# Optimization experiments

Measured on AMD Instinct MI355X. Metric: run time of the kernel, lower is better.

## Reference

```python
import jax, jax.numpy as jnp
from jax import lax
import numpy as np

D_MODEL = 1024
BATCH = 16
SEQ = 2048
DEPTH = 2

GRID_W = 64
CTX_LEN = 256
HEAD_DIM = 64
ROPE_THETA = 10000.0
NORM_EPS = 1e-6
Q_BLOCK = 128

A_HEADS = 8
A_KV_HEADS = 2
A_Q_W = A_HEADS * HEAD_DIM
A_KV_W = A_KV_HEADS * HEAD_DIM
B_HEADS = 8
B_Q_LORA = 384
B_KV_LORA = 256
B_NOPE = 64
B_ROPE = 32
B_V = 64
C_HEADS = 8
C_W = C_HEADS * HEAD_DIM
C_DECAY_LORA = 64
C_AAA_LORA = 64
C_GATE_LORA = 128
C_GN_EPS = 64e-5
D_HEADS = 8
D_W = D_HEADS * HEAD_DIM
NA_ROWS = 8
NA_COLS = 16

N_BRANCH = 4
BRANCH_W = 512
D_FF = 4 * D_MODEL

A_IN = A_Q_W + 2 * A_KV_W
B_IN = B_Q_LORA + B_KV_LORA + B_ROPE
C_IN = 3 * C_W + 2 * C_DECAY_LORA + 2 * C_AAA_LORA + C_GATE_LORA
D_IN = 3 * D_W
GATE_IN = N_BRANCH * D_MODEL
N_IN = A_IN + B_IN + C_IN + D_IN + GATE_IN


def _split(p, widths):
    cuts = [int(v) for v in np.cumsum(widths)[:-1]]
    return jnp.split(p, cuts, axis=-1)


def rms_norm(x, g):
    xf = x.astype(jnp.float32)
    y = xf * lax.rsqrt(jnp.mean(xf * xf, axis=-1, keepdims=True) + NORM_EPS)
    return (y * g.astype(jnp.float32)).astype(x.dtype)


def modulate(h, shift, scale):
    return h * (1 + scale) + shift


def _rope_1d(x, pos):
    half = x.shape[-1] // 2
    inv = ROPE_THETA ** (-jnp.arange(half, dtype=jnp.float32) / half)
    ang = pos.astype(jnp.float32)[:, None] * inv[None, :]
    cos = jnp.cos(ang)[None, :, None, :]
    sin = jnp.sin(ang)[None, :, None, :]
    xf = x.astype(jnp.float32)
    x1, x2 = xf[..., :half], xf[..., half:]
    return jnp.concatenate([x1 * cos - x2 * sin, x1 * sin + x2 * cos], -1).astype(x.dtype)


def rope_2d(x, rows, cols):
    h = x.shape[-1] // 2
    return jnp.concatenate([_rope_1d(x[..., :h], rows), _rope_1d(x[..., h:], cols)], -1)


def block_attention(q, k, v):
    b, tq, hk, g, d = q.shape
    nb = tq // Q_BLOCK
    kf = k.astype(jnp.float32)
    vf = v.astype(jnp.float32)
    qb = jnp.moveaxis(q.reshape(b, nb, Q_BLOCK, hk, g, d), 1, 0)
    scale = d ** -0.5

    def one_block(qi):
        s = jnp.einsum('bqkgd,bskd->bkgqs', qi.astype(jnp.float32), kf) * scale
        p = jax.nn.softmax(s, axis=-1)
        return jnp.einsum('bkgqs,bskd->bqkgd', p, vf)

    o = lax.map(one_block, qb)
    return jnp.moveaxis(o, 0, 1).reshape(b, tq, hk * g * v.shape[-1]).astype(q.dtype)


def _gqa_heads(p, q_gain, k_gain, rows, cols):
    b, t, _ = p.shape
    q, k, v = _split(p, (A_Q_W, A_KV_W, A_KV_W))
    q = rms_norm(q.reshape(b, t, A_HEADS, HEAD_DIM), q_gain)
    k = rms_norm(k.reshape(b, t, A_KV_HEADS, HEAD_DIM), k_gain)
    v = v.reshape(b, t, A_KV_HEADS, HEAD_DIM)
    if rows is not None:
        q = rope_2d(q, rows, cols)
        k = rope_2d(k, rows, cols)
    return q.reshape(b, t, A_KV_HEADS, A_HEADS // A_KV_HEADS, HEAD_DIM), k, v


def gqa_mixer(p_lat, p_ctx, q_gain, k_gain, rows, cols, with_ctx):
    ql, kl, vl = _gqa_heads(p_lat, q_gain, k_gain, rows, cols)
    qc, kc, vc = _gqa_heads(p_ctx, q_gain, k_gain, None, None)
    o_lat = block_attention(ql, jnp.concatenate([kc, kl], 1), jnp.concatenate([vc, vl], 1))
    o_ctx = block_attention(qc, kc, vc) if with_ctx else None
    return o_lat, o_ctx


def _mla_heads(p, q_gain, kv_gain, w_q_up, w_kv_up, rows, cols):
    b, t, _ = p.shape
    cq, ckv, kr = _split(p, (B_Q_LORA, B_KV_LORA, B_ROPE))
    q = (rms_norm(cq, q_gain) @ w_q_up).reshape(b, t, B_HEADS, B_NOPE + B_ROPE)
    kv = (rms_norm(ckv, kv_gain) @ w_kv_up).reshape(b, t, B_HEADS, B_NOPE + B_V)
    q_nope, q_rope = q[..., :B_NOPE], q[..., B_NOPE:]
    k_nope, v = kv[..., :B_NOPE], kv[..., B_NOPE:]
    k_rope = kr.reshape(b, t, 1, B_ROPE)
    if rows is not None:
        q_rope = rope_2d(q_rope, rows, cols)
        k_rope = rope_2d(k_rope, rows, cols)
    k = jnp.concatenate([k_nope, jnp.broadcast_to(k_rope, (b, t, B_HEADS, B_ROPE))], -1)
    q = jnp.concatenate([q_nope, q_rope], -1)
    return q[:, :, :, None, :], k, v


def mla_mixer(p_lat, p_ctx, q_gain, kv_gain, w_q_up, w_kv_up, rows, cols, with_ctx):
    ql, kl, vl = _mla_heads(p_lat, q_gain, kv_gain, w_q_up, w_kv_up, rows, cols)
    qc, kc, vc = _mla_heads(p_ctx, q_gain, kv_gain, w_q_up, w_kv_up, None, None)
    o_lat = block_attention(ql, jnp.concatenate([kc, kl], 1), jnp.concatenate([vc, vl], 1))
    o_ctx = block_attention(qc, kc, vc) if with_ctx else None
    return o_lat, o_ctx


def _rwkv_prepare(z, mu, w0, w_decay, a0, w_aaa, w_gate, k_k, k_a):
    f = lambda t: t.astype(jnp.float32)
    b, t, _ = z.shape
    zf = f(z)
    zp = jnp.pad(zf, ((0, 0), (1, 1), (0, 0)))
    zf = zf + (0.5 * (zp[:, :-2] + zp[:, 2:]) - zf) * f(mu)
    r, k, v, w_lo_f, w_lo_b, a_lo_f, a_lo_b, g_lo = _split(
        zf, (C_W, C_W, C_W, C_DECAY_LORA, C_DECAY_LORA, C_AAA_LORA, C_AAA_LORA, C_GATE_LORA))
    heads = lambda u: u.reshape(b, t, C_HEADS, HEAD_DIM)
    kk = heads(k * f(k_k))
    kk = kk / jnp.maximum(jnp.sqrt(jnp.sum(kk * kk, -1, keepdims=True)), 1e-12)
    decays, aas, ks = [], [], []
    for d, (w_lo, a_lo) in enumerate(((w_lo_f, a_lo_f), (w_lo_b, a_lo_b))):
        logw = -jax.nn.softplus(-(f(w0[d]) + jnp.tanh(w_lo) @ f(w_decay[d]))) - 0.5
        decays.append(heads(jnp.exp(-jnp.exp(logw))))
        a = jax.nn.sigmoid(f(a0[d]) + a_lo @ f(w_aaa[d]))
        aas.append(heads(a))
        ks.append(heads(k * (1 + (a - 1) * f(k_a))))
    g = jax.nn.sigmoid(g_lo) @ f(w_gate)
    return heads(r), heads(v), kk, ks, decays, aas, g


def _wkv_scan(r, w, k, v, kk, a, s0, reverse):
    def step(S, inp):
        r_t, w_t, k_t, v_t, kk_t, a_t = inp
        sa = jnp.einsum('bhvk,bhk->bhv', S, kk_t)
        S = (S * w_t[:, :, None, :] - sa[..., None] * (kk_t * a_t)[:, :, None, :]
             + v_t[..., None] * k_t[:, :, None, :])
        return S, jnp.einsum('bhvk,bhk->bhv', S, r_t)
    xs = tuple(jnp.moveaxis(u, 1, 0) for u in (r, w, k, v, kk, a))
    S, ys = lax.scan(step, s0, xs, reverse=reverse)
    return jnp.moveaxis(ys, 0, 1), S


def _rwkv_out(y, r, v, ks, g, r_k, gn_w, gn_b, dtype):
    b, t = y.shape[:2]
    mean = jnp.mean(y, -1, keepdims=True)
    var = jnp.mean(jnp.square(y - mean), -1, keepdims=True)
    yn = ((y - mean) * lax.rsqrt(var + C_GN_EPS)).reshape(b, t, C_W)
    yn = yn * gn_w.astype(jnp.float32) + gn_b.astype(jnp.float32)
    bonus = jnp.sum(r * (ks[0] + ks[1]) * r_k.astype(jnp.float32), -1, keepdims=True) * v
    return ((yn + bonus.reshape(b, t, C_W)) * g).astype(dtype)


def rwkv_mixer(z_lat, z_ctx, mu, w0, w_decay, a0, w_aaa, w_gate, k_k, k_a, r_k, gn_w, gn_b, with_ctx):
    rl, vl, kkl, ksl, wl, al, gl = _rwkv_prepare(z_lat, mu, w0, w_decay, a0, w_aaa, w_gate, k_k, k_a)
    rc, vc, kkc, ksc, wc, ac, gc = _rwkv_prepare(z_ctx, mu, w0, w_decay, a0, w_aaa, w_gate, k_k, k_a)
    s0 = jnp.zeros((z_lat.shape[0], C_HEADS, HEAD_DIM, HEAD_DIM), jnp.float32)
    y_lat, y_ctx = [], []
    for d in range(2):
        rev = d == 1
        yc, s_ctx = _wkv_scan(rc, wc[d], ksc[d], vc, kkc, ac[d], s0, rev)
        yl, _ = _wkv_scan(rl, wl[d], ksl[d], vl, kkl, al[d], s_ctx, rev)
        y_lat.append(yl)
        y_ctx.append(yc)
    o_lat = _rwkv_out(y_lat[0] + y_lat[1], rl, vl, ksl, gl, r_k, gn_w, gn_b, z_lat.dtype)
    o_ctx = _rwkv_out(y_ctx[0] + y_ctx[1], rc, vc, ksc, gc, r_k, gn_w, gn_b, z_ctx.dtype) if with_ctx else None
    return o_lat, o_ctx


def _heads(u, h):
    b, n, _ = u.shape
    return u.reshape(b, n, h, -1)


def nat_mixer(p_lat, p_ctx, rel_bias, with_ctx):
    ql, kl, vl = [_heads(u, D_HEADS) for u in _split(p_lat, (D_W, D_W, D_W))]
    qc, kc, vc = [_heads(u, D_HEADS) for u in _split(p_ctx, (D_W, D_W, D_W))]
    b, s, h, d = ql.shape
    n_rows = s // GRID_W
    kr = min(NA_ROWS, n_rows)
    n_nb = kr * NA_COLS
    scale = d ** -0.5
    kcf, vcf = kc.astype(jnp.float32), vc.astype(jnp.float32)
    qg = jnp.moveaxis(ql.reshape(b, n_rows, GRID_W, h, d), 1, 0)
    kg = kl.astype(jnp.float32).reshape(b, n_rows, GRID_W, h, d)
    vg = vl.astype(jnp.float32).reshape(b, n_rows, GRID_W, h, d)
    col = jnp.arange(GRID_W)
    col_idx = jnp.clip(col - NA_COLS // 2, 0, GRID_W - NA_COLS)[:, None] + jnp.arange(NA_COLS)[None, :]
    dcol = col_idx - col[:, None] + (NA_COLS - 1)

    def one_row(args):
        r, q_r = args
        q_r = q_r.astype(jnp.float32)
        r0 = jnp.clip(r - kr // 2, 0, n_rows - kr)
        k_nb = lax.dynamic_slice_in_dim(kg, r0, kr, axis=1)[:, :, col_idx]
        v_nb = lax.dynamic_slice_in_dim(vg, r0, kr, axis=1)[:, :, col_idx]
        drow = r0 + jnp.arange(kr) - r + (NA_ROWS - 1)
        bias = rel_bias[:, drow[None, :, None], dcol[:, None, :]].astype(jnp.float32)
        s_nb = (jnp.einsum('bqhd,brqjhd->bhqrj', q_r, k_nb) * scale + bias[None]).reshape(b, h, GRID_W, n_nb)
        s_cx = jnp.einsum('bqhd,bchd->bhqc', q_r, kcf) * scale
        pr = jax.nn.softmax(jnp.concatenate([s_nb, s_cx], -1), axis=-1)
        p_nb = pr[..., :n_nb].reshape(b, h, GRID_W, kr, NA_COLS)
        return (jnp.einsum('bhqrj,brqjhd->bqhd', p_nb, v_nb)
                + jnp.einsum('bhqc,bchd->bqhd', pr[..., n_nb:], vcf))

    o = lax.map(one_row, (jnp.arange(n_rows), qg))
    o_lat = jnp.moveaxis(o, 0, 1).reshape(b, s, h * d).astype(p_lat.dtype)
    o_ctx = block_attention(qc[:, :, :, None, :], kc, vc) if with_ctx else None
    return o_lat, o_ctx


def _merge(outs, gate_logits, w_branch, w_out):
    b, t, _ = gate_logits.shape
    gates = jax.nn.sigmoid(gate_logits).reshape(b, t, N_BRANCH, D_MODEL)
    y = gates[:, :, 0] * (outs[0] @ w_branch[0])
    for i in range(1, N_BRANCH):
# ... rest of the reference not shown
```

## Files before the change

kernel.hip:

```cpp
#include <hip/hip_runtime.h>
#include <hip/hip_cooperative_groups.h>
#include <stdint.h>
#include <cstdio>
namespace cg = cooperative_groups;

typedef unsigned short u16;
typedef __attribute__((ext_vector_type(8))) short bf16x8;
typedef __attribute__((ext_vector_type(4))) float f32x4;
typedef __attribute__((ext_vector_type(2))) float v2f;
#define DI __device__ __forceinline__

#ifndef PR_ABL
#define PR_ABL 0
#endif
constexpr int SMEM_BYTES = 73728;
constexpr int SMEM_DYN = SMEM_BYTES + 64;
constexpr int DM = 1024, TL = 2304;
constexpr int BC = 8, NCHUNK = 2, TC = BC * TL;
constexpr int NP = 4992;
constexpr int PA_Q = 0, PA_K = 512, PA_V = 640, PB_CQ = 768, PB_CKV = 1152, PB_KR = 1408;
constexpr int PC_R = 1440, PC_K = 1952, PC_V = 2464, PC_WLO = 2976, PC_ALO = 3104, PC_GLO = 3232;
constexpr int PD_Q = 3360, PD_K = 3872, PD_V = 4384;
constexpr int O_A = 0, O_B = 768, O_C = 1440, O_D = 3360;

// ... 127 lines not shown
  }
  __syncthreads();
}

__device__ void phase0(const Params& p, unsigned char* smem) {
  float* fsm = (float*)smem;
  const int tid = otid();
  const int n_conv = 2 * CONV_TILES_PER_LAYER;
  const int n_pad = 2 * 48;
  const int n_ada = 2 * 16 * 24;
  const int total = n_conv + n_pad + n_ada + 1;
  u16* wbase = (u16*)(p.ws + OFF_W);
  for (int it = blockIdx.x; it < total; it += gridDim.x) {
    if (it < n_conv) {
      int l = it / CONV_TILES_PER_LAYER, r = it - l * CONV_TILES_PER_LAYER;
      int job = 0;
      for (; job < 16; ++job) {
        int nt = (CONVTAB[job][3] >> 6) * ((CONVTAB[job][6] + 63) >> 6);
        if (r < nt) break;
        r -= nt;
      }
      const int K = CONVTAB[job][3], ld = CONVTAB[job][4], col0 = CONVTAB[job][5], ncols = CONVTAB[job][6];
      const int nkt = K >> 6;
      const int kt = r % nkt, ntile = r / nkt;
      const float* src = p.in[CONVTAB[job][0]] + (size_t)l * CONVTAB[job][1] + CONVTAB[job][2] + col0;
      u16* dst = wbase + (size_t)l * W_TOTAL + CONVTAB[job][7];
      conv_tile(src, ld, kt * 64, ntile * 64, ncols, dst, K, fsm, tid);
    } else if (it < n_conv + n_pad) {
      int r = it - n_conv;
      int l = r / 48, q = r - l * 48;
      u16* dst = wbase + (size_t)l * W_TOTAL + W_IN + (size_t)(4896 + q * 2) * 1024;
      *(uint4*)(dst + tid * 8) = make_uint4(0, 0, 0, 0);
    } else if (it < n_conv + n_pad + n_ada) {
      int r = it - n_conv - n_pad;
      int l = r / 384; r -= l * 384;
      int kc = r / 24, nb = r - kc * 24;
      for (int idx = tid; idx < 17 * 64; idx += 256) {
        int rr = idx >> 6, k = idx & 63;
        float cv = (rr < 16) ? p.in[1][rr * 1024 + kc * 64 + k] : p.in[3][kc * 64 + k];
        fsm[idx] = cv / (1.f + expf(-cv));
      }
      __syncthreads();
      const int n = nb * 256 + tid;
      float acc[17];
#pragma unroll
      for (int i = 0; i < 17; ++i) acc[i] = 0.f;
      const float* wp = p.in[4] + ((size_t)l * 1024 + kc * 64) * 6144 + n;
#pragma unroll 4
      for (int k = 0; k < 64; ++k) {
        float w = wp[(size_t)k * 6144];
#pragma unroll
        for (int i = 0; i < 17; ++i) acc[i] += fsm[i * 64 + k] * w;
      }
      float bias = (kc == 0) ? p.in[5][l * 6144 + n] : 0.f;
      float* mod = (float*)(p.ws + OFF_MOD);
#pragma unroll
      for (int i = 0; i < 17; ++i) atomicAdd(&mod[(size_t)(l * 17 + i) * 6144 + n], acc[i] + bias);
      __syncthreads();
    } else {
      float* ra = (float*)(p.ws + OFF_ROPE);
      float* rb = ra + 64 * 16 * 2;
      for (int idx = tid; idx < 64 * 16; idx += 256) {
        int pos = idx >> 4, i = idx & 15;
        float inv = powf(10000.f, -(float)i / 16.f);
        float ang = (float)pos * inv;
        ra[idx * 2] = cosf(ang); ra[idx * 2 + 1] = sinf(ang);
      }
      for (int idx = tid; idx < 64 * 8; idx += 256) {
        int pos = idx >> 3, i = idx & 7;
        float inv = powf(10000.f, -(float)i / 8.f);
        float ang = (float)pos * inv;
        rb[idx * 2] = cosf(ang); rb[idx * 2 + 1] = sinf(ang);
      }
    }
  }
}

__device__ void phase_norm(const Params& p, int chunk, int l, int which, bool latonly) {
  const int tid = otid();
  const int lane = tid & 63, wave = tid >> 6;
  const float* g = p.in[which == 0 ? 6 : 7] + l * 1024;
  const float* mod = (const float*)(p.ws + OFF_MOD) + (size_t)l * 17 * 6144;
  u16* H = (u16*)(p.ws + OFF_H);
  for (int row = blockIdx.x * 4 + wave; row < TC; row += gridDim.x * 4) {
    int j = row % TL;
    if (latonly && j < 256) continue;
    const float* src = (which == 0 && l == 0) ? xin_row(p, chunk, row) : (const float*)x1_row(p, chunk, row);
    const float* mr = mod + (size_t)mod_row(chunk, row) * 6144 + which * 3072;
    float4 v[4];
    float ss = 0.f;
#pragma unroll
    for (int i = 0; i < 4; ++i) {
      v[i] = *(const float4*)(src + i * 256 + lane * 4);
      ss += v[i].x * v[i].x + v[i].y * v[i].y + v[i].z * v[i].z + v[i].w * v[i].w;
    }
    ss = wave_sum(ss);
    float rs = rsqrtf(ss * (1.f / 1024.f) + 1e-6f);
#pragma unroll
    for (int i = 0; i < 4; ++i) {
      int c = i * 256 + lane * 4;
      float4 gg = *(const float4*)(g + c);
      float4 sh = *(const float4*)(mr + c);
      float4 sc = *(const float4*)(mr + 1024 + c);
      float a0 = v[i].x * rs * gg.x * (1.f + sc.x) + sh.x;
      float a1 = v[i].y * rs * gg.y * (1.f + sc.y) + sh.y;
      float a2 = v[i].z * rs * gg.z * (1.f + sc.z) + sh.z;
      float a3 = v[i].w * rs * gg.w * (1.f + sc.w) + sh.w;
      *(uint2*)(H + (size_t)row * 1024 + c) = make_uint2(pack2(a0, a1), pack2(a2, a3));
    }
  }
}

__device__ void phase_final(const Params& p, int chunk) {
  const int tid = otid();
  const int lane = tid & 63, wave = tid >> 6;
  const float* g = p.in[31];
  for (int r = blockIdx.x * 4 + wave; r < BC * 2048; r += gridDim.x * 4) {
    float* px = p.out + ((size_t)chunk * BC * 2048 + r) * DM;
    float4 v[4];
    float ss = 0.f;
#pragma unroll
    for (int i = 0; i < 4; ++i) {
      v[i] = *(const float4*)(px + i * 256 + lane * 4);
      ss += v[i].x * v[i].x + v[i].y * v[i].y + v[i].z * v[i].z + v[i].w * v[i].w;
    }
    ss = wave_sum(ss);
    float rs = rsqrtf(ss * (1.f / 1024.f) + 1e-6f);
#pragma unroll
    for (int i = 0; i < 4; ++i) {
      int c = i * 256 + lane * 4;
      float4 gg = *(const float4*)(g + c);
      *(float4*)(px + c) = make_float4(v[i].x * rs * gg.x, v[i].y * rs * gg.y, v[i].z * rs * gg.z, v[i].w * rs * gg.w);
    }
  }
}

#define GEMM_WAIT_VM(n) asm volatile("s_waitcnt vmcnt(" #n ")" ::: "memory")
DI void raw_barrier() { asm volatile("s_waitcnt lgkmcnt(0)" ::: "memory"); __builtin_amdgcn_s_barrier(); }
template <int MI, int NI, bool TR>
DI void gemm_dma(const u16* __restrict__ A, int lda, const u16* __restrict__ Bt, int ldb, int K, f32x4 (&acc)[MI][NI],
                 unsigned char* smem, const int tid) {
  constexpr int BM = 32 * MI, BN = 32 * NI;
  constexpr int SB = (BM + BN) * 64;
  constexpr int NS = (73728 / SB) >= 4 ? 4 : 3;
  constexpr int LA = BM / 64, LB = BN / 64, LPT = LA + LB;
  static_assert(LPT == 3 || LPT == 4 || LPT == 6, "unexpected tile");
  const int lane = tid & 63, wave = tid >> 6, l15 = lane & 15, quad = lane >> 4;
  const int wm = wave >> 1, wn = wave & 1;
  const int drow = tid >> 2;
  const int g4 = (0x1230 >> (((drow >> 2) & 3) * 4)) & 3;
  const int dc = (tid & 3) ^ g4;
  const u16* Asrc = A + (size_t)drow * lda + dc * 8;
  const u16* Bsrc = Bt + (size_t)drow * ldb + dc * 8;
  unsigned char* dstw = smem + (tid & ~63) * 16;
  auto issue = [&](int kt, int buf) {
    const int ko = kt * 32;
#pragma unroll
    for (int j = 0; j < LA; ++j)
      __builtin_amdgcn_global_load_lds((const unsigned*)(Asrc + (size_t)(j * 64) * lda + ko), (unsigned*)(dstw + buf * SB + j * 4096), 16, 0, 0);
#pragma unroll
    for (int j = 0; j < LB; ++j)
      __builtin_amdgcn_global_load_lds((const unsigned*)(Bsrc + (size_t)(j * 64) * ldb + ko), (unsigned*)(dstw + buf * SB + (LA + j) * 4096), 16, 0, 0);
  };
  const int rg4 = (0x1230 >> ((l15 >> 2) * 4)) & 3;
  const int aoff = (wm * 16 * MI + l15) * 64 + ((quad ^ rg4) * 16);
  const int boff = BM * 64 + (wn * 16 * NI + l15) * 64 + ((quad ^ rg4) * 16);
  const int nk = K >> 5;
  GEMM_WAIT_VM(0);
#pragma unroll
  for (int s_ = 0; s_ < NS - 1; ++s_)
    if (s_ < nk) issue(s_, s_);
  int buf = 0;
  for (int kt = 0; kt < nk; ++kt) {
    const int rem = nk - 1 - kt;
    if (NS == 4) {
      if (rem >= 2) { if (LPT == 3) GEMM_WAIT_VM(6); else if (LPT == 4) GEMM_WAIT_VM(8); else GEMM_WAIT_VM(12); }
      else if (rem == 1) { if (LPT == 3) GEMM_WAIT_VM(3); else if (LPT == 4) GEMM_WAIT_VM(4); else GEMM_WAIT_VM(6); }
      else GEMM_WAIT_VM(0);
    } else {
      if (rem >= 1) { if (LPT == 3) GEMM_WAIT_VM(3); else if (LPT == 4) GEMM_WAIT_VM(4); else GEMM_WAIT_VM(6); }
      else GEMM_WAIT_VM(0);
    }
    raw_barrier();
    if (kt + NS - 1 < nk) { int nb = buf + NS - 1; if (nb >= NS) nb -= NS; issue(kt + NS - 1, nb); }
    const unsigned char* st = smem + buf * SB;
    bf16x8 af[MI], bfr[NI];
#pragma unroll
    for (int mi = 0; mi < MI; ++mi) af[mi] = *(const bf16x8*)(st + aoff + mi * 1024);
#pragma unroll
    for (int ni = 0; ni < NI; ++ni) bfr[ni] = *(const bf16x8*)(st + boff + ni * 1024);
    __builtin_amdgcn_s_setprio(1);
#pragma unroll
    for (int mi = 0; mi < MI; ++mi)
#pragma unroll
      for (int ni = 0; ni < NI; ++ni)
        acc[mi][ni] = TR ? __builtin_amdgcn_mfma_f32_16x16x32_bf16(bfr[ni], af[mi], acc[mi][ni], 0, 0, 0)
                         : __builtin_amdgcn_mfma_f32_16x16x32_bf16(af[mi], bfr[ni], acc[mi][ni], 0, 0, 0);
    __builtin_amdgcn_s_setprio(0);
    if (++buf == NS) buf = 0;
  }
  raw_barrier();
}

DI bool tile_map(int t, int nMg, int nNt, bool latonly, int MT, int& mt, int& nt) {
  int x = t & 7, rest = t >> 3;
  int ni = rest & 7, q = rest >> 3;
  int mg = q % nMg, ng = q / nMg;
  nt = ng * 8 + ni;
  if (nt >= nNt) return false;
  int mti = mg * 8 + x;
  if (MT == 128) mt = latonly ? ((mti >> 4) * 18 + 2 + (mti & 15)) : mti;
  else mt = latonly ? ((mti >> 3) * 9 + 1 + (mti & 7)) : mti;
  return true;
}

template <int MI, int NI, bool TR, class Epi>
__device__ void gemm_phase(const u16* A, int lda, const u16* Bt, int K, int N, bool latonly, Epi epi, unsigned char* smem) {
  constexpr int BM = 32 * MI, BN = 32 * NI;
  const int nMg = (BM == 128) ? (latonly ? 16 : 18) : (latonly ? 8 : 9);
  const int nNt = N / BN;
  const int total = 64 * nMg * ((nNt + 7) >> 3);
  const int tid = otid();
  const int lane = tid & 63, wave = tid >> 6, l15 = lane & 15, quad = lane >> 4;
  const int wm = wave >> 1, wn = wave & 1;
  for (int t = blockIdx.x; t < total; t += gridDim.x) {
    int mt, nt;
    if (!tile_map(t, nMg, nNt, latonly, BM, mt, nt)) continue;
    const int m0 = mt * BM, n0 = nt * BN;
    f32x4 acc[MI][NI];
#pragma unroll
    for (int mi = 0; mi < MI; ++mi)
#pragma unroll
      for (int ni = 0; ni < NI; ++ni) acc[mi][ni] = (f32x4){0.f, 0.f, 0.f, 0.f};
    gemm_dma<MI, NI, TR>(A + (size_t)m0 * lda, lda, Bt + (size_t)n0 * K, K, K, acc, smem, tid);
#pragma unroll
    for (int mi = 0; mi < MI; ++mi)
#pragma unroll
      for (int ni = 0; ni < NI; ++ni) {
        if (TR) epi(m0 + wm * 16 * MI + mi * 16 + l15, n0 + wn * 16 * NI + ni * 16 + quad * 4, acc[mi][ni]);
        else epi(m0 + wm * 16 * MI + mi * 16 + quad * 4, n0 + wn * 16 * NI + ni * 16 + l15, acc[mi][ni]);
      }
  }
}

struct EpiStore {
  u16* C; int ldc;
  DI void operator()(int r, int c0, f32x4 v) const {
    *(uint2*)(C + (size_t)r * ldc + c0) = make_uint2(pack2(v[0], v[1]), pack2(v[2], v[3]));
  }
};
struct EpiKV {
  u16* KB; u16* VtB;
  DI void operator()(int r0, int c, f32x4 v) const {
    int bl = r0 / TL, j0 = r0 - bl * TL;
    int head = c >> 7, w = c & 127;
    if (w < 64) {
#pragma unroll
      for (int j = 0; j < 4; ++j) KB[((size_t)(bl * 8 + head) * TL + j0 + j) * 96 + w] = f2bf(v[j]);
    } else {
      *(uint2*)(VtB + ((size_t)(bl * 8 + head) * 64 + (w - 64)) * TL + j0) = make_uint2(pack2(v[0], v[1]), pack2(v[2], v[3]));
    }
  }
};
struct EpiRelu2 {
  u16* C;
  DI void operator()(int r, int c0, f32x4 v) const {
    float t0 = fmaxf(v[0], 0.f), t1 = fmaxf(v[1], 0.f), t2 = fmaxf(v[2], 0.f), t3 = fmaxf(v[3], 0.f);
    *(uint2*)(C + (size_t)r * 4096 + c0) = make_uint2(pack2(t0 * t0, t1 * t1), pack2(t2 * t2, t3 * t3));
  }
};
struct EpiResid {
  Params p; int chunk; const float* mod; int gofs; bool from_input;
  DI void operator()(int r, int c0, f32x4 v) const {
    const float4 gt = *(const float4*)(mod + (size_t)mod_row(chunk, r) * 6144 + gofs + c0);
    float* dst = x1_row(p, chunk, r) + c0;
    const float4 xin = from_input ? *(const float4*)(xin_row(p, chunk, r) + c0) : *(const float4*)dst;
    *(float4*)dst = make_float4(xin.x + gt.x * v[0], xin.y + gt.y * v[1], xin.z + gt.z * v[2], xin.w + gt.w * v[3]);
  }
};

__device__ void phase_merge(const Params& p, int l, bool latonly, unsigned char* smem) {
  const u16* H = (const u16*)(p.ws + OFF_H);
  const u16* P = (const u16*)(p.ws + OFF_P);
  const u16* W = (const u16*)(p.ws + OFF_W) + (size_t)l * W_TOTAL;
  u16* YM = (u16*)(p.ws + OFF_YM);
  const int nMg = latonly ? 16 : 18;
  const int nNt = 16;
  const int total = 64 * nMg * 2;
  const int tid = otid();
  const int lane = tid & 63, wave = tid >> 6, l15 = lane & 15, quad = lane >> 4;
  const int wm = wave >> 1, wn = wave & 1;
  for (int t = blockIdx.x; t < total; t += gridDim.x) {
    int mt, nt;
    if (!tile_map(t, nMg, nNt, latonly, 128, mt, nt)) continue;
    const int m0 = mt * 128, n0 = nt * 64;
    f32x4 y[4][2];
#pragma unroll
    for (int mi = 0; mi < 4; ++mi)
#pragma unroll
      for (int ni = 0; ni < 2; ++ni) y[mi][ni] = (f32x4){0.f, 0.f, 0.f, 0.f};
    for (int i = 0; i < 4; ++i) {
      const int ocol = (i == 0) ? O_A : (i == 1) ? O_B : (i == 2) ? O_C : O_D;
      f32x4 g[4][2], b[4][2];
#pragma unroll
      for (int mi = 0; mi < 4; ++mi)
#pragma unroll
        for (int ni = 0; ni < 2; ++ni) { g[mi][ni] = (f32x4){0.f, 0.f, 0.f, 0.f}; b[mi][ni] = (f32x4){0.f, 0.f, 0.f, 0.f}; }
      gemm_dma<4, 2, true>(H + (size_t)m0 * 1024, 1024, W + W_G + (size_t)(i * 1024 + n0) * 1024, 1024, 1024, g, smem, tid);
      gemm_dma<4, 2, true>(P + (size_t)m0 * NP + ocol, NP, W + W_BR + (size_t)(i * 1024 + n0) * 512, 512, 512, b, smem, tid);
#pragma unroll
      for (int mi = 0; mi < 4; ++mi)
#pragma unroll
        for (int ni = 0; ni < 2; ++ni)
#pragma unroll
          for (int j = 0; j < 4; ++j) y[mi][ni][j] += sigmoidf_(g[mi][ni][j]) * b[mi][ni][j];
    }
#pragma unroll
    for (int mi = 0; mi < 4; ++mi)
#pragma unroll
      for (int ni = 0; ni < 2; ++ni)
        *(uint2*)(YM + (size_t)(m0 + wm * 64 + mi * 16 + l15) * 1024 + n0 + wn * 32 + ni * 16 + quad * 4) =
            make_uint2(pack2(y[mi][ni][0], y[mi][ni][1]), pack2(y[mi][ni][2], y[mi][ni][3]));
  }
}

__device__ void transpose64(const u16* __restrict__ src, int lds_, u16* __restrict__ dst, int ldd, u16* tile, const int tid) {
  {
    const int r = tid >> 2, c = (tid & 3) * 16;
    uint4 a = *(const uint4*)(src + (size_t)r * lds_ + c);
    uint4 b = *(const uint4*)(src + (size_t)r * lds_ + c + 8);
    uint32_t* t32 = (uint32_t*)(tile + r * 66 + c);
    t32[0] = a.x; t32[1] = a.y; t32[2] = a.z; t32[3] = a.w; t32[4] = b.x; t32[5] = b.y; t32[6] = b.z; t32[7] = b.w;
  }
  __syncthreads();
  {
    const int d = tid >> 2, tc = (tid & 3) * 16;
    uint32_t w[8];
#pragma unroll
    for (int i = 0; i < 8; ++i) w[i] = (uint32_t)tile[(tc + 2 * i) * 66 + d] | ((uint32_t)tile[(tc + 2 * i + 1) * 66 + d] << 16);
    uint4* o = (uint4*)(dst + (size_t)d * ldd + tc);
    o[0] = make_uint4(w[0], w[1], w[2], w[3]);
    o[1] = make_uint4(w[4], w[5], w[6], w[7]);
  }
  __syncthreads();
}

__device__ void phase_prep(const Params& p, int l, u16* sm) {
  const int tid = otid();
  const int lane = tid & 63, wave = tid >> 6;
  u16* P = (u16*)(p.ws + OFF_P);
  u16* KA = (u16*)(p.ws + OFF_KA);
  u16* VtA = (u16*)(p.ws + OFF_VTA);
  u16* KB = (u16*)(p.ws + OFF_KB);
  u16* VtD = (u16*)(p.ws + OFF_VTD);
  u16* GL = (u16*)(p.ws + OFF_GL);
  const float* ropeA = (const float*)(p.ws + OFF_ROPE);
  const float* ropeB = ropeA + 64 * 16 * 2;
  const float aqg = p.in[9][l * 64 + lane], akg = p.in[10][l * 64 + lane];
  const float* bqg = p.in[11] + l * 384;
  const float* bkvg = p.in[12] + l * 256;
  const float* mu = p.in[15] + l * 1920;
  for (int tok = blockIdx.x * 4 + wave; tok < TC; tok += gridDim.x * 4) {
    const int bl = tok / TL, j = tok - bl * TL;
    const bool islat = j >= 256;
    const int jj = j - 256;
    const int grow = (jj >> 6) & 31, gcol = jj & 63;
    u16* pr = P + (size_t)tok * NP;
    float ca = 1.f, sa = 0.f;
    if (islat) {
      int pos = (lane < 32) ? grow : gcol;
      ca = ropeA[(pos * 16 + (lane & 15)) * 2];
      sa = ropeA[(pos * 16 + (lane & 15)) * 2 + 1];
    }
    for (int h = 0; h < 10; ++h) {
      float x = bf2f(pr[h * 64 + lane]);
      float ss = wave_sum(x * x);
      float y = x * rsqrtf(ss * (1.f / 64.f) + 1e-6f) * (h < 8 ? aqg : akg);
      float yp = __shfl_xor(y, 16);
      float o = ((lane & 16) == 0) ? (y * ca - yp * sa) : (yp * sa + y * ca);
      if (h < 8) pr[h * 64 + lane] = f2bf(o);
      else KA[((size_t)(bl * 2 + (h - 8)) * TL + j) * 64 + lane] = f2bf(o);
    }
    {
      float x[6], ss = 0.f;
#pragma unroll
      for (int i = 0; i < 6; ++i) { x[i] = bf2f(pr[PB_CQ + lane + 64 * i]); ss += x[i] * x[i]; }
      ss = wave_sum(ss);
      float rs = rsqrtf(ss * (1.f / 384.f) + 1e-6f);
#pragma unroll
      for (int i = 0; i < 6; ++i) pr[PB_CQ + lane + 64 * i] = f2bf(x[i] * rs * bqg[lane + 64 * i]);
    }
    {
      float x[4], ss = 0.f;
#pragma unroll
      for (int i = 0; i < 4; ++i) { x[i] = bf2f(pr[PB_CKV + lane + 64 * i]); ss += x[i] * x[i]; }
      ss = wave_sum(ss);
      float rs = rsqrtf(ss * (1.f / 256.f) + 1e-6f);
#pragma unroll
      for (int i = 0; i < 4; ++i) pr[PB_CKV + lane + 64 * i] = f2bf(x[i] * rs * bkvg[lane + 64 * i]);
    }
    {
      float x = bf2f(pr[PB_KR + (lane & 31)]);
      float xp = __shfl_xor(x, 8);
      float o = x;
      if (islat) {
        int pos = ((lane & 31) < 16) ? grow : gcol;
        float c = ropeB[(pos * 8 + (lane & 7)) * 2], s = ropeB[(pos * 8 + (lane & 7)) * 2 + 1];
        o = ((lane & 8) == 0) ? (x * c - xp * s) : (xp * s + x * c);
      }
      if (lane < 32) {
        u16 ob = f2bf(o);
#pragma unroll
        for (int h = 0; h < 8; ++h) KB[((size_t)(bl * 8 + h) * TL + j) * 96 + 64 + lane] = ob;
      }
    }
    {
      const bool hasp = islat ? (jj > 0) : (j > 0);
      const bool hasn = islat ? (jj < 2047) : (j < 255);
#pragma unroll
      for (int i = 0; i < 2; ++i) {
        int c = lane + 64 * i;
        float cur = bf2f(pr[PC_GLO + c]);
        float pv = hasp ? bf2f(pr[PC_GLO + c - NP]) : 0.f;
        float nv = hasn ? bf2f(pr[PC_GLO + c + NP]) : 0.f;
        float z = cur + (0.5f * (pv + nv) - cur) * mu[1792 + c];
        GL[(size_t)tok * 128 + c] = f2bf(sigmoidf_(z));
      }
    }
  }
  for (int it = blockIdx.x; it < (TC / 64) * 10; it += gridDim.x) {
    int tg = it / 10, hh = it - tg * 10;
    int tok0 = tg * 64, bl = tok0 / TL, j0 = tok0 - bl * TL;
    if (hh < 2) transpose64(P + (size_t)tok0 * NP + PA_V + hh * 64, NP, VtA + ((size_t)(bl * 2 + hh) * 64) * TL + j0, TL, sm, tid);
    else transpose64(P + (size_t)tok0 * NP + PD_V + (hh - 2) * 64, NP, VtD + ((size_t)(bl * 8 + hh - 2) * 64) * TL + j0, TL, sm, tid);
  }
}

template <int DQK, int NQ, int MODE>
__device__ void flash_item(const u16* __restrict__ Qp, int ldq, const u16* __restrict__ Kp, int ldk, const u16* __restrict__ Vtp,
                           int ntiles, u16* __restrict__ Op, int ldo, float scale, bool ropeq, int qtok0,
                           const float* __restrict__ ropeB, int nat_r, const float* __restrict__ bias_g, unsigned char* smem, const int tid, const int abl) {
  constexpr int KS = DQK / 32;
  constexpr int DCH = DQK / 8;
  constexpr int KB_ = 64 * DQK * 2;
  constexpr int SBF = KB_ + 8192;
  constexpr int NS = (DQK == 64) ? 4 : 3;
  constexpr int LK = (64 * DCH) / 256, LPT = LK + 2;
  float* sBias = (float*)(smem + NS * SBF);
  const int lane = tid & 63, wave = tid >> 6, l15 = lane & 15, quad = lane >> 4;
  const float L2E = 1.4426950408889634f;
  int r0 = 0;
  if (MODE == 1) {
    r0 = min(max(nat_r - 4, 0), 24);
    for (int i = tid; i < 15 * 31; i += 256) sBias[i] = bias_g[i];
  }
  bf16x8 qf[NQ][KS];
#pragma unroll
  for (int qi = 0; qi < NQ; ++qi) {
    const int row = wave * 16 * NQ + qi * 16 + l15;
#pragma unroll
    for (int ks = 0; ks < KS; ++ks) qf[qi][ks] = *(const bf16x8*)(Qp + (size_t)row * ldq + ks * 32 + quad * 8);
    if (DQK == 96 && ropeq) {
      bf16x8 own = qf[qi][KS - 1];
      bf16x8 par = *(const bf16x8*)(Qp + (size_t)row * ldq + 64 + (quad ^ 1) * 8);
      const int qt = qtok0 + row;
      const int pos = (quad < 2) ? ((qt >> 6) & 31) : (qt & 63);
      bf16x8 res;
#pragma unroll
      for (int i = 0; i < 8; ++i) {
        float c = ropeB[(pos * 8 + i) * 2], s = ropeB[(pos * 8 + i) * 2 + 1];
        float xo = bf2f((u16)own[i]), xp = bf2f((u16)par[i]);
        float o = ((quad & 1) == 0) ? (xo * c - xp * s) : (xp * s + xo * c);
        res[i] = (short)f2bf(o);
      }
      qf[qi][KS - 1] = res;
    }
  }
  auto koff = [&](int t) -> int { return (MODE == 1) ? ((t < 8) ? (256 + (r0 + t) * 64) : ((t - 8) * 64)) : t * 64; };
  unsigned char* dstw = smem + (tid & ~63) * 16;
  auto issue = [&](int t, int buf) {
    const int ko = koff(t);
#pragma unroll
    for (int i = 0; i < LK; ++i) {
      const int L = tid + 256 * i;
      int row, c;
      if (DQK == 64) { row = L >> 3; c = (L & 7) ^ (row & 7); }
      else { row = L / 12; const int pp = L - row * 12; c = (pp & ~3) | ((pp & 3) ^ ((0x1230 >> (((row >> 2) & 3) * 4)) & 3)); }
      __builtin_amdgcn_global_load_lds((const unsigned*)(Kp + (size_t)(ko + row) * ldk + c * 8), (unsigned*)(dstw + buf * SBF + i * 4096), 16, 0, 0);
    }
#pragma unroll
    for (int i = 0; i < 2; ++i) {
      const int L = tid + 256 * i;
      const int d = L >> 3, c = (L & 7) ^ (d & 7);
      __builtin_amdgcn_global_load_lds((const unsigned*)(Vtp + (size_t)d * TL + ko + c * 8), (unsigned*)(dstw + buf * SBF + KB_ + i * 4096), 16, 0, 0);
    }
  };
  int koffs[KS];
#pragma unroll
  for (int ks = 0; ks < KS; ++ks) {
    const int c = ks * 4 + quad;
    if (DQK == 64) koffs[ks] = l15 * 128 + ((c ^ (l15 & 7)) * 16);
    else koffs[ks] = l15 * 192 + (((c & ~3) | ((c & 3) ^ ((0x1230 >> ((l15 >> 2) * 4)) & 3))) * 16);
  }
  int voffs[2][2];
#pragma unroll
  for (int kk = 0; kk < 2; ++kk)
#pragma unroll
    for (int ab = 0; ab < 2; ++ab) {
      const int keyb = ((2 * kk + ab) * 16 + quad * 4) * 2;
      const int c = keyb >> 4;
      voffs[kk][ab] = l15 * 128 + ((c ^ (l15 & 7)) * 16) + (keyb & 15);
    }
  f32x4 o[4][NQ];
  float m[NQ], lsum[NQ];
#pragma unroll
  for (int qi = 0; qi < NQ; ++qi) {
    m[qi] = -INFINITY; lsum[qi] = 0.f;
#pragma unroll
    for (int dt = 0; dt < 4; ++dt) o[dt][qi] = (f32x4){0.f, 0.f, 0.f, 0.f};
  }
  const int qc = wave * 16 + l15;
  const int st = min(max(qc - 8, 0), 48);
  GEMM_WAIT_VM(0);
#pragma unroll
  for (int s_ = 0; s_ < NS - 1; ++s_)
    if (s_ < ntiles) issue(s_, s_);
  int buf = 0;
  for (int t = 0; t < ntiles; ++t) {
    if (!(abl & 4)) {
      const int rem = ntiles - 1 - t;
      if (NS == 4) {
        if (rem >= 2) GEMM_WAIT_VM(8); else if (rem == 1) GEMM_WAIT_VM(4); else GEMM_WAIT_VM(0);
      } else {
        if (rem >= 1) GEMM_WAIT_VM(5); else GEMM_WAIT_VM(0);
      }
    }
    if (!(abl & 8)) raw_barrier();
    if (!(abl & 4) && t + NS - 1 < ntiles) { int nb = buf + NS - 1; if (nb >= NS) nb -= NS; issue(t + NS - 1, nb); }
    const unsigned char* k_s = smem + buf * SBF;
    const unsigned char* v_s = k_s + KB_;
    f32x4 s[4][NQ];
    {
      bf16x8 kf[4][KS];
#pragma unroll
      for (int kt = 0; kt < 4; ++kt)
#pragma unroll
        for (int ks = 0; ks < KS; ++ks) kf[kt][ks] = *(const bf16x8*)(k_s + kt * 16 * DQK * 2 + koffs[ks]);
      __builtin_amdgcn_sched_barrier(0);
#pragma unroll
      for (int kt = 0; kt < 4; ++kt) {
#pragma unroll
        for (int qi = 0; qi < NQ; ++qi) s[kt][qi] = (f32x4){0.f, 0.f, 0.f, 0.f};
#pragma unroll
        for (int ks = 0; ks < KS; ++ks)
#pragma unroll
          for (int qi = 0; qi < NQ; ++qi) s[kt][qi] = __builtin_amdgcn_mfma_f32_16x16x32_bf16(kf[kt][ks], qf[qi][ks], s[kt][qi], 0, 0, 0);
      }
    }
    uint2 vfa[2][4], vfb[2][4];
#pragma unroll
    for (int kk = 0; kk < 2; ++kk)
#pragma unroll
      for (int dt = 0; dt < 4; ++dt) {
        vfa[kk][dt] = *(const uint2*)(v_s + dt * 2048 + voffs[kk][0]);
        vfb[kk][dt] = *(const uint2*)(v_s + dt * 2048 + voffs[kk][1]);
      }
    __builtin_amdgcn_sched_barrier(0);
    const float c2 = scale * L2E;
    if (MODE == 1 && t < 8) {
      const int drow = r0 + t - nat_r + 7;
#pragma unroll
      for (int kt = 0; kt < 4; ++kt)
#pragma unroll
        for (int j = 0; j < 4; ++j) {
          int kc = kt * 16 + quad * 4 + j;
          bool valid = (kc >= st) && (kc < st + 16);
          int bi = drow * 31 + (kc - qc + 15);
          bi = valid ? bi : 0;
          float bv = sBias[bi];
          s[kt][0][j] = valid ? (s[kt][0][j] * c2 + bv * L2E) : -INFINITY;
        }
    }
    const bool pre = (MODE == 1 && t < 8);
    bf16x8 pb[NQ][2];
    if (abl & 1) {
#pragma unroll
      for (int qi = 0; qi < NQ; ++qi)
#pragma unroll
        for (int kk = 0; kk < 2; ++kk) {
          uint4 u = make_uint4(pack2(s[2 * kk][qi][0], s[2 * kk][qi][1]), pack2(s[2 * kk][qi][2], s[2 * kk][qi][3]),
                               pack2(s[2 * kk + 1][qi][0], s[2 * kk + 1][qi][1]), pack2(s[2 * kk + 1][qi][2], s[2 * kk + 1][qi][3]));
          pb[qi][kk] = __builtin_bit_cast(bf16x8, u);
        }
    } else
#pragma unroll
    for (int qi = 0; qi < NQ; ++qi) {
      float mx = fmaxf(fmaxf(s[0][qi][0], s[0][qi][1]), fmaxf(s[0][qi][2], s[0][qi][3]));
#pragma unroll
      for (int kt = 1; kt < 4; ++kt) mx = fmaxf(mx, fmaxf(fmaxf(s[kt][qi][0], s[kt][qi][1]), fmaxf(s[kt][qi][2], s[kt][qi][3])));
      mx = xq_max(mx);
      const float cc = pre ? 1.f : c2;
      const float mnew = fmaxf(m[qi], mx * cc);
      const float alpha = __builtin_amdgcn_exp2f(m[qi] - mnew);
      m[qi] = mnew;
      float ps = 0.f;
#pragma unroll
      for (int kt = 0; kt < 4; ++kt)
#pragma unroll
        for (int j = 0; j < 4; ++j) {
          float pv = __builtin_amdgcn_exp2f(s[kt][qi][j] * cc - mnew);
          s[kt][qi][j] = pv;
          ps += pv;
        }
      lsum[qi] = lsum[qi] * alpha + ps;
#pragma unroll
      for (int dt = 0; dt < 4; ++dt)
#pragma unroll
        for (int j = 0; j < 4; ++j) o[dt][qi][j] *= alpha;
#pragma unroll
      for (int kk = 0; kk < 2; ++kk) {
        uint4 u = make_uint4(pack2(s[2 * kk][qi][0], s[2 * kk][qi][1]), pack2(s[2 * kk][qi][2], s[2 * kk][qi][3]),
                             pack2(s[2 * kk + 1][qi][0], s[2 * kk + 1][qi][1]), pack2(s[2 * kk + 1][qi][2], s[2 * kk + 1][qi][3]));
        pb[qi][kk] = __builtin_bit_cast(bf16x8, u);
      }
    }
#pragma unroll
    for (int kk = 0; kk < 2; ++kk)
#pragma unroll
      for (int dt = 0; dt < 4; ++dt) {
        uint4 vv = make_uint4(vfa[kk][dt].x, vfa[kk][dt].y, vfb[kk][dt].x, vfb[kk][dt].y);
        bf16x8 av = __builtin_bit_cast(bf16x8, vv);
#pragma unroll
// ... 519 lines not shown
```

Baseline: 10.07 ms.

## Widen merge GEMM tiles to 128 columns with bf16-packed accumulators

The merge phase now uses 128x128 output tiles instead of 128x64, which halves the tile count and the redundant re-reading of the H and P A-operands across column tiles. To limit register pressure from the larger tiles, the sigmoid gate values and the running branch sum are stored as packed bf16 pairs instead of fp32. The LDS destination base for global_load_lds is made wave-uniform through readfirstlane, which lets the compiler treat it as a scalar. The risks are higher VGPR use lowering occupancy, and precision loss from accumulating the four-branch sum in bf16.

```diff
diff --git a/kernel.hip b/kernel.hip
--- a/kernel.hip
+++ b/kernel.hip
@@ -303,7 +303,7 @@
   const int dc = (tid & 3) ^ g4;
   const u16* Asrc = A + (size_t)drow * lda + dc * 8;
   const u16* Bsrc = Bt + (size_t)drow * ldb + dc * 8;
-  unsigned char* dstw = smem + (tid & ~63) * 16;
+  unsigned char* dstw = smem + __builtin_amdgcn_readfirstlane(tid >> 6) * 1024;
   auto issue = [&](int kt, int buf) {
     const int ko = kt * 32;
 #pragma unroll
@@ -436,42 +436,58 @@
   const u16* W = (const u16*)(p.ws + OFF_W) + (size_t)l * W_TOTAL;
   u16* YM = (u16*)(p.ws + OFF_YM);
   const int nMg = latonly ? 16 : 18;
-  const int nNt = 16;
-  const int total = 64 * nMg * 2;
+  const int nNt = 8;
+  const int total = 64 * nMg;
   const int tid = otid();
   const int lane = tid & 63, wave = tid >> 6, l15 = lane & 15, quad = lane >> 4;
   const int wm = wave >> 1, wn = wave & 1;
   for (int t = blockIdx.x; t < total; t += gridDim.x) {
     int mt, nt;
     if (!tile_map(t, nMg, nNt, latonly, 128, mt, nt)) continue;
-    const int m0 = mt * 128, n0 = nt * 64;
-    f32x4 y[4][2];
+    const int m0 = mt * 128, n0 = nt * 128;
+    uint2 yp[4][4];
 #pragma unroll
     for (int mi = 0; mi < 4; ++mi)
 #pragma unroll
-      for (int ni = 0; ni < 2; ++ni) y[mi][ni] = (f32x4){0.f, 0.f, 0.f, 0.f};
+      for (int ni = 0; ni < 4; ++ni) yp[mi][ni] = make_uint2(0u, 0u);
     for (int i = 0; i < 4; ++i) {
       const int ocol = (i == 0) ? O_A : (i == 1) ? O_B : (i == 2) ? O_C : O_D;
-      f32x4 g[4][2], b[4][2];
+      uint2 gp[4][4];
+      {
+        f32x4 g[4][4];
+#pragma unroll
+        for (int mi = 0; mi < 4; ++mi)
+#pragma unroll
+          for (int ni = 0; ni < 4; ++ni) g[mi][ni] = (f32x4){0.f, 0.f, 0.f, 0.f};
+        gemm_dma<4, 4, true>(H + (size_t)m0 * 1024, 1024, W + W_G + (size_t)(i * 1024 + n0) * 1024, 1024, 1024, g, smem, tid);
+#pragma unroll
+        for (int mi = 0; mi < 4; ++mi)
+#pragma unroll
+          for (int ni = 0; ni < 4; ++ni)
+            gp[mi][ni] = make_uint2(pack2(sigmoidf_(g[mi][ni][0]), sigmoidf_(g[mi][ni][1])), pack2(sigmoidf_(g[mi][ni][2]), sigmoidf_(g[mi][ni][3])));
+      }
+      f32x4 b[4][4];
 #pragma unroll
       for (int mi = 0; mi < 4; ++mi)
 #pragma unroll
-        for (int ni = 0; ni < 2; ++ni) { g[mi][ni] = (f32x4){0.f, 0.f, 0.f, 0.f}; b[mi][ni] = (f32x4){0.f, 0.f, 0.f, 0.f}; }
-      gemm_dma<4, 2, true>(H + (size_t)m0 * 1024, 1024, W + W_G + (size_t)(i * 1024 + n0) * 1024, 1024, 1024, g, smem, tid);
-      gemm_dma<4, 2, true>(P + (size_t)m0 * NP + ocol, NP, W + W_BR + (size_t)(i * 1024 + n0) * 512, 512, 512, b, smem, tid);
+        for (int ni = 0; ni < 4; ++ni) b[mi][ni] = (f32x4){0.f, 0.f, 0.f, 0.f};
+      gemm_dma<4, 4, true>(P + (size_t)m0 * NP + ocol, NP, W + W_BR + (size_t)(i * 1024 + n0) * 512, 512, 512, b, smem, tid);
 #pragma unroll
       for (int mi = 0; mi < 4; ++mi)
 #pragma unroll
-        for (int ni = 0; ni < 2; ++ni)
-#pragma unroll
-          for (int j = 0; j < 4; ++j) y[mi][ni][j] += sigmoidf_(g[mi][ni][j]) * b[mi][ni][j];
+        for (int ni = 0; ni < 4; ++ni) {
+          const float y0 = lo2f(yp[mi][ni].x) + lo2f(gp[mi][ni].x) * b[mi][ni][0];
+          const float y1 = hi2f(yp[mi][ni].x) + hi2f(gp[mi][ni].x) * b[mi][ni][1];
+          const float y2 = lo2f(yp[mi][ni].y) + lo2f(gp[mi][ni].y) * b[mi][ni][2];
+          const float y3 = hi2f(yp[mi][ni].y) + hi2f(gp[mi][ni].y) * b[mi][ni][3];
+          yp[mi][ni] = make_uint2(pack2(y0, y1), pack2(y2, y3));
+        }
     }
 #pragma unroll
     for (int mi = 0; mi < 4; ++mi)
 #pragma unroll
-      for (int ni = 0; ni < 2; ++ni)
-        *(uint2*)(YM + (size_t)(m0 + wm * 64 + mi * 16 + l15) * 1024 + n0 + wn * 32 + ni * 16 + quad * 4) =
-            make_uint2(pack2(y[mi][ni][0], y[mi][ni][1]), pack2(y[mi][ni][2], y[mi][ni][3]));
+      for (int ni = 0; ni < 4; ++ni)
+        *(uint2*)(YM + (size_t)(m0 + wm * 64 + mi * 16 + l15) * 1024 + n0 + wn * 64 + ni * 16 + quad * 4) = yp[mi][ni];
   }
 }
 
@@ -628,7 +644,7 @@
     }
   }
   auto koff = [&](int t) -> int { return (MODE == 1) ? ((t < 8) ? (256 + (r0 + t) * 64) : ((t - 8) * 64)) : t * 64; };
-  unsigned char* dstw = smem + (tid & ~63) * 16;
+  unsigned char* dstw = smem + __builtin_amdgcn_readfirstlane(tid >> 6) * 1024;
   auto issue = [&](int t, int buf) {
     const int ko = koff(t);
 #pragma unroll
```

Result: faster. 9.736 ms (-3.3%).
